# Kernel optimization log

Measured on AMD Instinct MI355X. Metric: run time of the kernel, lower is better.

Reference implementation:

```python
"""Hybrid bidirectional encoder trunk: 2 layers of parallel head groups (Hymba-style).

Each layer computes:
  h   = RMSNorm(x)
  p   = h @ W_in                          single combined projection, columns split as
        [fourier group u (512) | q (8x64) | k (2x64) | v (2x64)]
  yF  = Re(FFT2_{positions, channels}(u)) @ W_f + b_f       (FNet-style Fourier group)
  yA  = windowed GQA (|i-j| <= 128, learned per-head sink logit, QK-norm, RoPE),
        computed over banded 128-query blocks against 384-key bands
  x   = x + concat(RMSNorm(yF), RMSNorm(yA)) @ W_o
  h   = RMSNorm(x)
  x   = x + (silu(g) * u) @ W_down,  [g,u] = DWConv3_centred(h @ W_up)   (ConvFFN)

Inputs: x (BATCH, SEQ, D_MODEL) float32, per-layer parameters stacked on a leading DEPTH axis.
Output: (BATCH, SEQ, D_MODEL).
"""
import math
import jax, jax.numpy as jnp
from jax import lax

D_MODEL = 1024
BATCH = 4
SEQ = 4096
DEPTH = 2

HEAD_DIM = 64
MIX_WIDTH = D_MODEL
FOURIER_WIDTH = MIX_WIDTH // 2
N_HEADS = (MIX_WIDTH - FOURIER_WIDTH) // HEAD_DIM
N_KV_HEADS = 2
KV_GROUP = N_HEADS // N_KV_HEADS
WINDOW = 128
BLOCK = 128
ROPE_THETA = 10000.0
D_FF = 2816
CONV_WIDTH = 3
EPS = 1e-6
Q_COLS = N_HEADS * HEAD_DIM
KV_COLS = N_KV_HEADS * HEAD_DIM
IN_COLS = FOURIER_WIDTH + Q_COLS + 2 * KV_COLS


def rmsnorm(x, g):
    xf = x.astype(jnp.float32)
    y = xf * lax.rsqrt(jnp.mean(xf * xf, axis=-1, keepdims=True) + EPS)
    return (y * g.astype(jnp.float32)).astype(x.dtype)


def rope(x):
    s, d = x.shape[1], x.shape[-1]
    inv_freq = 1.0 / (ROPE_THETA ** (jnp.arange(0, d, 2, dtype=jnp.float32) / d))
    ang = jnp.arange(s, dtype=jnp.float32)[:, None] * inv_freq[None, :]
    cos = jnp.cos(ang)[None, :, None, :]
    sin = jnp.sin(ang)[None, :, None, :]
    xf = x.astype(jnp.float32)
    x1, x2 = xf[..., : d // 2], xf[..., d // 2:]
    return jnp.concatenate([x1 * cos - x2 * sin, x2 * cos + x1 * sin], axis=-1).astype(x.dtype)


def fourier_mix(u, w_f, b_f):
    f = jnp.fft.fft2(u.astype(jnp.float32), axes=(1, 2), norm="ortho").real.astype(u.dtype)
    return f @ w_f + b_f


def windowed_gqa(q, k, v, sink):
    b, s, _, d = q.shape
    nb = s // BLOCK
    qb = q.reshape(b, nb, BLOCK, N_KV_HEADS, KV_GROUP, d)
    pad = ((0, 0), (BLOCK, BLOCK), (0, 0), (0, 0))
    kp, vp = jnp.pad(k, pad), jnp.pad(v, pad)
    kb = jnp.concatenate([kp[:, i * BLOCK: i * BLOCK + s].reshape(b, nb, BLOCK, N_KV_HEADS, d) for i in range(3)], axis=2)
    vb = jnp.concatenate([vp[:, i * BLOCK: i * BLOCK + s].reshape(b, nb, BLOCK, N_KV_HEADS, d) for i in range(3)], axis=2)
    scores = jnp.einsum("bnqkgd,bnjkd->bnkgqj", qb, kb).astype(jnp.float32) / math.sqrt(d)
    blk = jnp.arange(nb)[:, None]
    qpos = blk * BLOCK + jnp.arange(BLOCK)[None, :]
    kpos = blk * BLOCK - BLOCK + jnp.arange(3 * BLOCK)[None, :]
    valid = (kpos[:, None, :] >= 0) & (kpos[:, None, :] < s) & (jnp.abs(qpos[:, :, None] - kpos[:, None, :]) <= WINDOW)
    scores = jnp.where(valid[None, :, None, None], scores, jnp.finfo(jnp.float32).min)
    sink_col = jnp.broadcast_to(sink.astype(jnp.float32).reshape(1, 1, N_KV_HEADS, KV_GROUP, 1, 1), scores.shape[:-1] + (1,))
    probs = jax.nn.softmax(jnp.concatenate([scores, sink_col], axis=-1), axis=-1)[..., :-1]
    out = jnp.einsum("bnkgqj,bnjkd->bnqkgd", probs.astype(v.dtype), vb)
    return out.reshape(b, s, N_HEADS * d)


def dwconv_centred(h, w, bias):
    hp = jnp.pad(h, ((0, 0), (1, 1), (0, 0)))
    return hp[:, :-2] * w[0] + hp[:, 1:-1] * w[1] + hp[:, 2:] * w[2] + bias


def setup_inputs(seed: int = 0) -> dict:
    key = jax.random.key(seed)
    ks = jax.random.split(key, 16)
    f32 = jnp.float32
    res_scale = (2.0 * DEPTH) ** -0.5

    def nrm(k, shape, scale):
        return jax.random.normal(k, shape, f32) * scale

    return {
        "x": nrm(ks[0], (BATCH, SEQ, D_MODEL), 1.0),
        "norm1": 1.0 + nrm(ks[1], (DEPTH, D_MODEL), 0.02),
        "w_in": nrm(ks[2], (DEPTH, D_MODEL, IN_COLS), D_MODEL ** -0.5),
        "w_fourier": nrm(ks[3], (DEPTH, FOURIER_WIDTH, FOURIER_WIDTH), FOURIER_WIDTH ** -0.5),
        "b_fourier": nrm(ks[4], (DEPTH, FOURIER_WIDTH), 0.02),
        "q_norm": 1.0 + nrm(ks[5], (DEPTH, HEAD_DIM), 0.02),
        "k_norm": 1.0 + nrm(ks[6], (DEPTH, HEAD_DIM), 0.02),
        "sink": nrm(ks[7], (DEPTH, N_HEADS), 0.5),
        "g_fourier_out": 1.0 + nrm(ks[8], (DEPTH, FOURIER_WIDTH), 0.02),
        "g_attn_out": 1.0 + nrm(ks[9], (DEPTH, Q_COLS), 0.02),
        "w_o": nrm(ks[10], (DEPTH, MIX_WIDTH, D_MODEL), MIX_WIDTH ** -0.5 * res_scale),
        "norm2": 1.0 + nrm(ks[11], (DEPTH, D_MODEL), 0.02),
        "w_up": nrm(ks[12], (DEPTH, D_MODEL, 2 * D_FF), D_MODEL ** -0.5),
        "conv_w": nrm(ks[13], (DEPTH, CONV_WIDTH, 2 * D_FF), CONV_WIDTH ** -0.5),
        "conv_b": nrm(ks[14], (DEPTH, 2 * D_FF), 0.02),
        "w_down": nrm(ks[15], (DEPTH, D_FF, D_MODEL), D_FF ** -0.5 * res_scale),
    }


def reference(x, norm1, w_in, w_fourier, b_fourier, q_norm, k_norm, sink, g_fourier_out, g_attn_out, w_o, norm2, w_up, conv_w, conv_b, w_down):
    b, s, _ = x.shape
    for l in range(DEPTH):
        h = rmsnorm(x, norm1[l])
        p = h @ w_in[l]
        u = p[..., :FOURIER_WIDTH]
        q = p[..., FOURIER_WIDTH:FOURIER_WIDTH + Q_COLS].reshape(b, s, N_HEADS, HEAD_DIM)
        k = p[..., FOURIER_WIDTH + Q_COLS:FOURIER_WIDTH + Q_COLS + KV_COLS].reshape(b, s, N_KV_HEADS, HEAD_DIM)
        v = p[..., FOURIER_WIDTH + Q_COLS + KV_COLS:].reshape(b, s, N_KV_HEADS, HEAD_DIM)

        y_f = fourier_mix(u, w_fourier[l], b_fourier[l])

        q = rope(rmsnorm(q, q_norm[l]))
        k = rope(rmsnorm(k, k_norm[l]))
        y_a = windowed_gqa(q, k, v, sink[l])

        mix = jnp.concatenate([rmsnorm(y_f, g_fourier_out[l]), rmsnorm(y_a, g_attn_out[l])], axis=-1)
        x = x + mix @ w_o[l]

        h = rmsnorm(x, norm2[l])
        up = dwconv_centred(h @ w_up[l], conv_w[l], conv_b[l])
        gate, val = up[..., :D_FF], up[..., D_FF:]
        x = x + (jax.nn.silu(gate) * val) @ w_down[l]
    return x
```

## Files before the change

kernel.hip:

```cpp
#include <hip/hip_runtime.h>
#include <cstdio>
#include <cstdint>
#include <cmath>
namespace pg8 {
#define PG8_LAS __attribute__((address_space(3)))
typedef unsigned short bf16_t;
typedef short bf16x8 __attribute__((ext_vector_type(8)));
typedef float f32x4 __attribute__((ext_vector_type(4)));
typedef unsigned u32x4 __attribute__((ext_vector_type(4)));
constexpr int BM = 256, BK = 64, HALF = 128, HTB = HALF * BK * 2  , STAGE_BYTES = 8 * HTB, NXCD = 8, WGM = 8;

__host__ __device__ __forceinline__ int lds_byte(int r, int c) { const int st = (r >> 4) * 2 + (c >> 5), rr = r & 15, cc = c & 31, ob = rr * 64 + cc * 2; return st * 1024 + (ob ^ (((ob >> 9) & 1) << 5)); }
__host__ __device__ __forceinline__ void stage_rc(int b, int& R, int& C) { const int st = b / 1024, sb = b % 1024, swz = sb ^ (((sb >> 9) & 1) << 5); R = (st >> 1) * 16 + swz / 64; C = (st & 1) * 32 + (swz % 64) / 2; }
__host__ __device__ __forceinline__ int perm32(int rho) { const int n = rho >> 4, i = rho & 15; return 8 * (i >> 2) + 4 * n + (i & 3); }

struct Unit { int pm, pn; };
struct Gemm { const bf16_t* A; const bf16_t* Bt; int M, N, K; };

struct StaticOrder {
    int nM, nN, nwg, G, c;
    __host__ __device__ void init(int M, int N, int G_, int c_) { nM = M / BM; nN = N / BM; nwg = nM * nN; G = G_; c = c_; }
    __host__ __device__ bool next(int i, Unit& u) const {
        const long L = (long)i * G + c; if (L >= nwg) return false;
        int wgid = (int)L; { const int q = nwg / NXCD, r = nwg % NXCD, xcd = wgid % NXCD, off = wgid / NXCD; wgid = (xcd < r ? xcd * (q + 1) : r * (q + 1) + (xcd - r) * q) + off; }
// ... 65 lines not shown
                        *(u32x4*)(dst + (size_t)row * ld + 8 * fq) = pack8(o1[0], o1[1]);
                        *(u32x4*)(dst + (size_t)row * ld + 32 + 8 * fq) = pack8(o2[0], o2[1]); }
            }
        }
    }
};

template <bool RSCALE, bool BIAS, bool SSQ> struct EpiStd {
    static constexpr bool PERM = true, AFTER_DRAIN = false, HAS_MID = false;
    bf16_t* O; int ldc; const float* SSX; const float* bias; float* SSO; int ssw; int mid_t;
    __device__ __forceinline__ void mid(f32x4 (&)[2][2][4][2], const Unit&, int, int, int, int) const {}
    __device__ __forceinline__ void operator()(const f32x4 (&acc)[2][2][4][2], const Unit& u, int wr, int wc, int fr, int fq) const {
        const int row0 = u.pm * BM + wr * 64 + fr, col0 = u.pn * BM + wc * 32 + 8 * fq;
        f32x4 bv[2][2];
#pragma unroll
        for (int bj = 0; bj < 2; ++bj)
#pragma unroll
            for (int n = 0; n < 2; ++n) bv[bj][n] = BIAS ? *(const f32x4*)(bias + col0 + bj * HALF + 4 * n) : (f32x4){0.f, 0.f, 0.f, 0.f};
#pragma unroll
        for (int ai = 0; ai < 2; ++ai)
#pragma unroll
            for (int m = 0; m < 4; ++m) { const int row = row0 + ai * HALF + m * 16; float s = 1.0f; if (RSCALE) s = rstd_of(sum16(SSX + (size_t)row * 16), 1.0f / 1024.0f);
                float q = 0.f;
#pragma unroll
                for (int bj = 0; bj < 2; ++bj) { const f32x4 v0 = acc[ai][bj][m][0] * s + bv[bj][0], v1 = acc[ai][bj][m][1] * s + bv[bj][1];
                    if (SSQ) q += dot4(v0) + dot4(v1);
                    *(u32x4*)(O + (size_t)row * ldc + col0 + bj * HALF) = pack8(v0, v1); }
                if (SSQ) { q += __shfl_xor(q, 16); q += __shfl_xor(q, 32); if (fq == 0) SSO[(size_t)row * ssw + 4 * u.pn + wc] = q; } }
    }
};

template <bool LSCALE> struct EpiRes {
    static constexpr bool PERM = true, AFTER_DRAIN = false, HAS_MID = LSCALE;
    float* X; bf16_t* XB; float* SSX; const PG8_LAS float* rs_tab; int mid_t;
    __device__ __forceinline__ void mid(f32x4 (&acc)[2][2][4][2], const Unit&, int wr, int, int fr, int) const {
#pragma unroll
        for (int ai = 0; ai < 2; ++ai)
#pragma unroll
            for (int m = 0; m < 4; ++m) { const float f = rs_tab[(ai * HALF + wr * 64 + m * 16 + fr) * 2];
#pragma unroll
                for (int bj = 0; bj < 2; ++bj)
#pragma unroll
                    for (int n = 0; n < 2; ++n) acc[ai][bj][m][n] = acc[ai][bj][m][n] * f; }
    }
    __device__ __forceinline__ void operator()(const f32x4 (&acc)[2][2][4][2], const Unit& u, int wr, int wc, int fr, int fq) const {
        const int row0 = u.pm * BM + wr * 64 + fr, col0 = u.pn * BM + wc * 32 + 8 * fq;
#pragma unroll
        for (int ai = 0; ai < 2; ++ai)
#pragma unroll
            for (int m = 0; m < 4; ++m) { const int row = row0 + ai * HALF + m * 16; float sc = 1.0f; if (LSCALE) sc = rs_tab[(ai * HALF + wr * 64 + m * 16 + fr) * 2 + 1];
                float q = 0.f;
#pragma unroll
                for (int bj = 0; bj < 2; ++bj) { float* xp = X + (size_t)row * 1024 + col0 + bj * HALF;
                    const f32x4 x0 = *(const f32x4*)xp + acc[ai][bj][m][0] * sc, x1 = *(const f32x4*)(xp + 4) + acc[ai][bj][m][1] * sc;
                    *(f32x4*)xp = x0; *(f32x4*)(xp + 4) = x1; q += dot4(x0) + dot4(x1);
                    *(u32x4*)(XB + (size_t)row * 1024 + col0 + bj * HALF) = pack8(x0, x1); }
                q += __shfl_xor(q, 16); q += __shfl_xor(q, 32); if (fq == 0) SSX[(size_t)row * 16 + 4 * u.pn + wc] = q; }
    }
};
struct OneUnit { Unit u; __device__ __forceinline__ bool next(int i, Unit& o) const { if (i != 0) return false; o = u; return true; }
    __device__ __forceinline__ void a_ready(const Unit&) const {} __device__ __forceinline__ void done(const Unit&) const {} };

template <class Epi, class Sched, bool ALIGN_EPI = false, bool SP2 = false>
__device__ __forceinline__ void gemm_phase(PG8_LAS unsigned char* lds, const Gemm g, const Sched& S, const Epi& E) {
    int tid_o = threadIdx.x; asm volatile("" : "+v"(tid_o));
    const int tid = tid_o, wid = __builtin_amdgcn_readfirstlane(tid >> 6), lane = tid & 63, wr = wid >> 2, wc = wid & 3, fr = lane & 15, fq = lane >> 4;
    const int K = g.K, nt = K / BK;
    unsigned voffA[2], voffB[2];
#pragma unroll
    for (int i = 0; i < 2; ++i) { int R, C; stage_rc(tid * 16 + i * 8192, R, C); const int Rb = Epi::PERM ? ((R & ~31) + perm32(R & 31)) : R;
        voffA[i] = (unsigned)(R * K + C) * 2u; voffB[i] = (unsigned)(Rb * K + C) * 2u; }
    const size_t kstep = (size_t)(BK * 2);
    const size_t hstep = (size_t)HALF * K * 2;
    const size_t tstep = 2 * hstep;
    const unsigned ldsw = (unsigned)wid * 1024u;
    const int aoff = lds_byte(wr * 64 + fr, fq * 8), boff = lds_byte(wc * 32 + fr, fq * 8);
#define PG8_SA(b, h) (((b) * 2 + (h)) * HTB)
#define PG8_SB(b, h) ((4 + (b) * 2 + (h)) * HTB)
#define PG8_STAGE(bufoff, gbase, voff) do { _Pragma("unroll") for (int _i = 0; _i < 2; ++_i) \
        __builtin_amdgcn_global_load_lds((const unsigned*)((const char*)(gbase) + (voff)[_i]), (PG8_LAS unsigned*)(lds + (bufoff) + ldsw + _i * 8192), 16, 0, 0); } while (0)
#define PG8_LDA(dst, b, h) do { _Pragma("unroll") for (int m = 0; m < 4; ++m) _Pragma("unroll") for (int k = 0; k < 2; ++k) dst[m][k] = *(const PG8_LAS bf16x8*)(lds + PG8_SA(b, h) + aoff + m * 2048 + k * 1024); } while (0)
#define PG8_LDB(dst, b, h) do { _Pragma("unroll") for (int n = 0; n < 2; ++n) _Pragma("unroll") for (int k = 0; k < 2; ++k) dst[n][k] = *(const PG8_LAS bf16x8*)(lds + PG8_SB(b, h) + boff + n * 2048 + k * 1024); } while (0)
#define PG8_MMA(ai, bj, At, Bt) do { __builtin_amdgcn_s_setprio(1); _Pragma("unroll") for (int m = 0; m < 4; ++m) _Pragma("unroll") for (int n = 0; n < 2; ++n) _Pragma("unroll") for (int k = 0; k < 2; ++k) \
        acc[ai][bj][m][n] = __builtin_amdgcn_mfma_f32_16x16x32_bf16(Bt[n][k], At[m][k], acc[ai][bj][m][n], 0, 0, 0); __builtin_amdgcn_s_setprio(0); } while (0)
#define PG8_WAIT_V(n) asm volatile("s_waitcnt vmcnt(" #n ")" ::: "memory")
#define PG8_WAIT_L(n) asm volatile("s_waitcnt lgkmcnt(" #n ")" ::: "memory")
#define PG8_BAR __builtin_amdgcn_s_barrier()
#define PG8_SCHED __builtin_amdgcn_sched_barrier(0)
    Unit cur, nxt; int ui = 0;
    if (!S.next(0, cur)) return;
// ... 270 lines not shown
#pragma unroll
            for (int mb = 0; mb < 2; ++mb)
#pragma unroll
                for (int r = 0; r < 16; ++r) { const int k2 = 32 * mb + crow(r, hi);
                    const float t = __shfl_xor(as[mb][r], 1); const float x = ac[mb][r] + ((lane & 1) ? -t : t);
                    out[(size_t)(b * 4096 + 64 * k2 + k1) * 1024 + 32 * cb + r32] = (bf16_t)(cvtpk_s(x, 0.f) & 0xffffu); } }
        asm volatile("s_waitcnt lgkmcnt(0)" ::: "memory");
    }
}
#undef SBAR
}

#ifndef PG8_SP2
#define PG8_SP2 true
#endif
#ifndef PG8_ALIGN
#define PG8_ALIGN true
#endif
constexpr int NWAVES = 8;
constexpr int BATCH = 4, SEQ = 4096, D = 1024, M = BATCH * SEQ, DEPTH = 2;
constexpr int FW = 512, NH = 8, HD = 64, INC = 1280, DFF = 2816, UPC = 5632, HALFFF = 1408;
constexpr size_t MiB = 1u << 20;
constexpr size_t WS_CTL = 0, CTL_ZERO_BYTES = 1 * MiB;
constexpr size_t WS_ROPEC = 1 * MiB, WS_ROPES = WS_ROPEC + 512 * 1024, WS_TW = 2 * MiB, WS_DC = WS_TW + 64 * 1024, WS_DS = WS_DC + 16 * 1024;
constexpr size_t WS_GCT = 3 * MiB;
constexpr size_t WS_WIN = 4 * MiB;
constexpr size_t WS_WF = 9 * MiB;
constexpr size_t WS_WO = 10 * MiB;
constexpr size_t WS_WUP = 14 * MiB;
constexpr size_t WS_WDN = 36 * MiB;
constexpr size_t WS_SSX = 47 * MiB;
constexpr size_t WS_XB = 48 * MiB;
constexpr size_t WS_ACT = 80 * MiB;
constexpr size_t WS_UPH = 168 * MiB;
constexpr size_t WS_U = 80 * MiB, WS_Q = 96 * MiB, WS_K = 112 * MiB, WS_V = 116 * MiB, WS_Z = 120 * MiB, WS_W = 152 * MiB, WS_F = 184 * MiB, WS_MIX = 200 * MiB, WS_SSF = 232 * MiB, WS_SSA = WS_SSF + 512 * 1024;
constexpr size_t WS_END = 256 * MiB;
static_assert(WS_UPH + (size_t)M * DFF * 2 == WS_END && WS_ACT + (size_t)M * DFF * 2 == WS_UPH && WS_XB + (size_t)M * D * 2 == WS_ACT, "d_ws map");
constexpr int CW_TMO = 0, CW_CODE = 1;
constexpr int CW_BAR = 4096;
constexpr int RING_OFF = 0, RING_BYTES = 131072;
constexpr int RS_OFF = 133120;
constexpr int LDSCTL_OFF = 139264, MISC_OFF = LDSCTL_OFF + 320;
constexpr int LDS_BYTES = 147456;
static_assert(att::LDS_BYTES <= RS_OFF && RS_OFF + 2048 <= LDSCTL_OFF && MISC_OFF + 128 <= LDS_BYTES, "LDS map");

#define GAS __attribute__((address_space(1)))
#define LAS __attribute__((address_space(3)))
typedef unsigned short bf16;
typedef unsigned v4u __attribute__((ext_vector_type(4)));
typedef float f32x4 __attribute__((ext_vector_type(4)));
typedef GAS unsigned gu32;
#define RLX_AGENT __ATOMIC_RELAXED, __HIP_MEMORY_SCOPE_AGENT
#define LDS_WAIT() asm volatile("s_waitcnt lgkmcnt(0)" ::: "memory")
#define VM_WAIT() asm volatile("s_waitcnt vmcnt(0)" ::: "memory")
__device__ __forceinline__ unsigned f2bf(float f) { unsigned u = __builtin_bit_cast(unsigned, f); return (u + 0x7fffu + ((u >> 16) & 1u)) >> 16; }
__device__ __forceinline__ unsigned pk2(float lo, float hi) { return f2bf(lo) | (f2bf(hi) << 16); }
__device__ __forceinline__ float bflo(unsigned w) { return __uint_as_float(w << 16); }
__device__ __forceinline__ float bfhi(unsigned w) { return __uint_as_float(w & 0xffff0000u); }
#define XB_TMO      128
#define XB_XCNT(j)  (256  + 64 * (j))
#define XB_XSUB(j)  (1280 + 64 * (j))
#define XB_XGEN(j)  (2304 + 64 * (j))
#define XB_TOP      3328
#define XB_TOPGEN   3392
#define XCD_BAR_WORDS 3456
#define XB_SPIN_CAP (1u << 18)

__device__ __forceinline__ unsigned xb_ld(unsigned* p)              { return __hip_atomic_load(p, __ATOMIC_RELAXED, __HIP_MEMORY_SCOPE_AGENT); }
__device__ __forceinline__ unsigned xb_add(unsigned* p, unsigned v) { return __hip_atomic_fetch_add(p, v, __ATOMIC_RELAXED, __HIP_MEMORY_SCOPE_AGENT); }
__device__ __forceinline__ unsigned xb_xcc_id() { return (unsigned)__builtin_amdgcn_s_getreg((3 << 11) | 20) & 0xFu; }
#define XB_SPIN(cond, bar) do { unsigned _sp = 0; while (cond) { __builtin_amdgcn_s_sleep(1); \
    if ((++_sp & 255u) == 0u) { if (xb_ld(&(bar)[XB_TMO])) break; if (_sp > XB_SPIN_CAP) { atomicAdd(&(bar)[XB_TMO], 1u); break; } } } } while (0)

struct XcdBarrier {
    unsigned* bar; unsigned x;
    volatile LAS unsigned* st;
};
// ... 35 lines not shown
            if (og + 1u == (tg + 1u) * nx) xb_add(&bar[XB_TOPGEN], 1u);
            else XB_SPIN(xb_ld(&bar[XB_TOPGEN]) == tg, bar);
            __builtin_amdgcn_fence(__ATOMIC_ACQUIRE, "agent");
            xb_add(&bar[XB_XGEN(b.x)], 1u);
            asm volatile("s_waitcnt vmcnt(0)" ::: "memory");
        } else {
            XB_SPIN(xb_ld(&bar[XB_XGEN(b.x)]) == gen, bar);
            __builtin_amdgcn_fence(__ATOMIC_ACQUIRE, "agent");
            asm volatile("s_waitcnt vmcnt(0)" ::: "memory");
        }
    }
    __syncthreads();
}

struct Args { const float* in[16]; float* out; unsigned char* ws; int ph_lo, ph_hi, li, pad; };

__device__ __forceinline__ float wave_sum(float v) {
#pragma unroll
    for (int o = 1; o < 64; o <<= 1) v += __shfl_xor(v, o);
    return v;
}
__device__ __forceinline__ void tr_item(const float* W, int K, int N, const float* gain, bf16* WT, int out_row0, LAS float* scr, int k0, int n0, int lane) {
#pragma unroll 8
    for (int i = 0; i < 32; ++i) { const int kk = 2 * i + (lane >> 5); const float gv = gain ? gain[k0 + kk] : 1.0f; scr[kk * 33 + (lane & 31)] = W[(size_t)(k0 + kk) * N + n0 + (lane & 31)] * gv; }
    LDS_WAIT(); asm volatile("" ::: "memory");
    const int c = lane & 7;
#pragma unroll
    for (int j = 0; j < 4; ++j) { const int n = (lane >> 3) + 8 * j; const LAS float* s = scr + (8 * c) * 33 + n;
        v4u o; o.x = pk2(s[0 * 33], s[1 * 33]); o.y = pk2(s[2 * 33], s[3 * 33]); o.z = pk2(s[4 * 33], s[5 * 33]); o.w = pk2(s[6 * 33], s[7 * 33]);
        *(GAS v4u*)(WT + (size_t)(out_row0 + n) * K + k0 + 8 * c) = o; }
    LDS_WAIT(); asm volatile("" ::: "memory");
}
__device__ __forceinline__ int win_pos(int n0) { if (n0 < 512) return n0; const int t = n0 - 512, slot = t >> 6, bj = (t >> 5) & 1; return 256 * (2 + (slot >> 2)) + 128 * bj + 32 * (slot & 3); }
__device__ __forceinline__ int wup_pos(int n0) { if (n0 < DFF) { const int hh = n0 / HALFFF; return hh * DFF + (n0 - hh * HALFFF); } const int t = n0 - DFF, hh = t / HALFFF; return hh * DFF + HALFFF + (t - hh * HALFFF); }

struct PArgs { const float *x, *norm1, *w_in, *w_f, *g_f, *g_a, *w_o, *norm2, *w_up, *w_down; float* out; unsigned char* ws; };
__device__ __forceinline__ void p0_prologue(const PArgs& P, LAS unsigned char* lds, int vcu, int G, int wave, int lane, int tid) {
    LAS float* scr = (LAS float*)(lds + RING_OFF + wave * 16384);
    const int gw = vcu * NWAVES + wave, NGW = G * NWAVES;
    unsigned char* ws = P.ws;
    constexpr int I_IN = (D / 64) * (INC / 32), I_F = (FW / 64) * (FW / 32), I_O = (D / 64) * (D / 32), I_UP = (D / 64) * (UPC / 32), I_DN = (DFF / 64) * (D / 32);
    constexpr int I_LAYER = I_IN + I_F + I_O + I_UP + I_DN;
    for (int it = gw; it < DEPTH * I_LAYER; it += NGW) {
        const int l = it / I_LAYER; int r = it - l * I_LAYER;
        if (r < I_IN) { const int nblk = INC / 32, k0 = 64 * (r / nblk), n0 = 32 * (r % nblk);
            tr_item(P.w_in + (size_t)l * D * INC, D, INC, P.norm1 + l * D, (bf16*)(ws + WS_WIN) + (size_t)l * INC * D, win_pos(n0), scr, k0, n0, lane); continue; } r -= I_IN;
        if (r < I_F) { const int nblk = FW / 32, k0 = 64 * (r / nblk), n0 = 32 * (r % nblk);
            tr_item(P.w_f + (size_t)l * FW * FW, FW, FW, nullptr, (bf16*)(ws + WS_WF) + (size_t)l * FW * FW, n0, scr, k0, n0, lane); continue; } r -= I_F;
        if (r < I_O) { const int nblk = D / 32, k0 = 64 * (r / nblk), n0 = 32 * (r % nblk);
            const float* gain = (k0 < FW) ? (P.g_f + l * FW) : (P.g_a + l * FW - FW);
            tr_item(P.w_o + (size_t)l * D * D, D, D, gain, (bf16*)(ws + WS_WO) + (size_t)l * D * D, n0, scr, k0, n0, lane); continue; } r -= I_O;
        if (r < I_UP) { const int nblk = UPC / 32, k0 = 64 * (r / nblk), n0 = 32 * (r % nblk);
            tr_item(P.w_up + (size_t)l * D * UPC, D, UPC, P.norm2 + l * D, (bf16*)(ws + WS_WUP) + (size_t)l * UPC * D, wup_pos(n0), scr, k0, n0, lane); continue; } r -= I_UP;
        { const int nblk = D / 32, k0 = 64 * (r / nblk), n0 = 32 * (r % nblk);
            tr_item(P.w_down + (size_t)l * DFF * D, DFF, D, nullptr, (bf16*)(ws + WS_WDN) + (size_t)l * D * DFF, n0, scr, k0, n0, lane); }
    }
    const int gt = vcu * (NWAVES * 64) + tid, NGT = G * NWAVES * 64;
    { float* rc = (float*)(ws + WS_ROPEC); float* rs = (float*)(ws + WS_ROPES);
      for (int i = gt; i < SEQ * 32; i += NGT) { const int pos = i >> 5, f = i & 31; const float inv_freq = 1.0f / powf(10000.0f, (float)(2 * f) / 64.0f); const float ang = (float)pos * inv_freq;
          float s, c; sincosf(ang, &s, &c); rc[i] = c; rs[i] = s; } }
    { float* tw = (float*)(ws + WS_TW);
      for (int i = gt; i < 64 * 64; i += NGT) { const int s2 = i >> 6, k1 = i & 63; const float a = (float)((k1 * s2) & 4095) * (2.0f / 4096.0f); tw[2 * i] = cospif(a); tw[2 * i + 1] = sinpif(a); } }
    { bf16* dc = (bf16*)(ws + WS_DC); bf16* ds = (bf16*)(ws + WS_DS);
      for (int i = gt; i < 64 * 64; i += NGT) { const int a = i >> 6, b2 = i & 63; const float t = (float)((a * b2) & 63) * (2.0f / 64.0f); dc[i] = (bf16)f2bf(cospif(t) * 0.125f); ds[i] = (bf16)f2bf(sinpif(t) * 0.125f); } }
    { bf16* gct = (bf16*)(ws + WS_GCT);
      const float sc = 0.04419417382415922f;
      for (int i = gt; i < FW * FW; i += NGT) { const int n = i >> 9, c = i & 511; const float t = (float)((c * n) & 511) * (2.0f / 512.0f);
          ((unsigned*)gct)[i] = pk2(cospif(t) * sc, sinpif(t) * sc); } }
    for (int m = gw; m < M; m += NGW) {
        const GAS f32x4* xr = (const GAS f32x4*)(P.x + (size_t)m * D) + lane; GAS f32x4* orow = (GAS f32x4*)(P.out + (size_t)m * D) + lane;
        GAS unsigned long long* o8 = (GAS unsigned long long*)((bf16*)(ws + WS_XB) + (size_t)m * D) + lane;
        float s = 0.f;
#pragma unroll
        for (int j = 0; j < 4; ++j) { const f32x4 v = xr[64 * j]; orow[64 * j] = v; s += (v.x * v.x + v.y * v.y) + (v.z * v.z + v.w * v.w);
            o8[64 * j] = (unsigned long long)pk2(v.x, v.y) | ((unsigned long long)pk2(v.z, v.w) << 32); }
        s += __shfl_xor(s, 1); s += __shfl_xor(s, 2);
        if ((lane & 3) == 0) ((float*)(ws + WS_SSX))[(size_t)m * 16 + (lane >> 2)] = s;
    }
}

__device__ __forceinline__ void act_phase(const bf16* UPH, bf16* ACT, const float* cw  , const float* cb  , int hh, int vcu, int G, int tid) {
    constexpr int NCG = HALFFF / 8;
    constexpr int RCH = 16;
    const int sub = tid / NCG, cg = tid - sub * NCG;
    if (sub >= 2) return;
    const int c0 = 8 * cg, gcol = HALFFF * hh + c0, vcol = DFF + HALFFF * hh + c0;
    float wg[3][8], wv[3][8], bg[8], bv[8];
#pragma unroll
    for (int t = 0; t < 3; ++t)
#pragma unroll
        for (int e = 0; e < 8; ++e) { wg[t][e] = cw[t * UPC + gcol + e]; wv[t][e] = cw[t * UPC + vcol + e]; }
#pragma unroll
    for (int e = 0; e < 8; ++e) { bg[e] = cb[gcol + e]; bv[e] = cb[vcol + e]; }
    for (int ch = 2 * vcu + sub; ch < M / RCH; ch += 2 * G) {
        const int r0 = ch * RCH;
        float pg[8], pvv[8], cg_[8], cv_[8];
        { const bool ok = (r0 & (SEQ - 1)) != 0;
          v4u a = {0u, 0u, 0u, 0u}, b = {0u, 0u, 0u, 0u};
          if (ok) { a = *(const v4u*)(UPH + (size_t)(r0 - 1) * DFF + c0); b = *(const v4u*)(UPH + (size_t)(r0 - 1) * DFF + HALFFF + c0); }
#pragma unroll
          for (int t = 0; t < 4; ++t) { pg[2 * t] = bflo(a[t]); pg[2 * t + 1] = bfhi(a[t]); pvv[2 * t] = bflo(b[t]); pvv[2 * t + 1] = bfhi(b[t]); } }
        { const v4u a = *(const v4u*)(UPH + (size_t)r0 * DFF + c0), b = *(const v4u*)(UPH + (size_t)r0 * DFF + HALFFF + c0);
#pragma unroll
          for (int t = 0; t < 4; ++t) { cg_[2 * t] = bflo(a[t]); cg_[2 * t + 1] = bfhi(a[t]); cv_[2 * t] = bflo(b[t]); cv_[2 * t + 1] = bfhi(b[t]); } }
#pragma unroll 4
        for (int r = r0; r < r0 + RCH; ++r) {
            const bool ok = ((r + 1) & (SEQ - 1)) != 0;
            v4u a = {0u, 0u, 0u, 0u}, b = {0u, 0u, 0u, 0u};
            if (ok) { a = *(const v4u*)(UPH + (size_t)(r + 1) * DFF + c0); b = *(const v4u*)(UPH + (size_t)(r + 1) * DFF + HALFFF + c0); }
            float ng[8], nv[8];
#pragma unroll
            for (int t = 0; t < 4; ++t) { ng[2 * t] = bflo(a[t]); ng[2 * t + 1] = bfhi(a[t]); nv[2 * t] = bflo(b[t]); nv[2 * t + 1] = bfhi(b[t]); }
            float o[8];
#pragma unroll
            for (int e = 0; e < 8; ++e) { const float gt_ = bg[e] + wg[0][e] * pg[e] + wg[1][e] * cg_[e] + wg[2][e] * ng[e]; const float vt = bv[e] + wv[0][e] * pvv[e] + wv[1][e] * cv_[e] + wv[2][e] * nv[e];
                o[e] = gt_ / (1.0f + __expf(-gt_)) * vt; pg[e] = cg_[e]; cg_[e] = ng[e]; pvv[e] = cv_[e]; cv_[e] = nv[e]; }
            v4u w; w.x = pk2(o[0], o[1]); w.y = pk2(o[2], o[3]); w.z = pk2(o[4], o[5]); w.w = pk2(o[6], o[7]);
            *(v4u*)(ACT + (size_t)r * DFF + HALFFF * hh + c0) = w;
        }
    }
}

constexpr int PH_PER_LAYER = 11, N_PHASES = 1 + DEPTH * PH_PER_LAYER;
typedef __attribute__((address_space(4))) const Args CArgs;
#define KARGS(A) CArgs* A = (CArgs*)__builtin_amdgcn_kernarg_segment_ptr(); asm volatile("" : "+s"(A))
#define OPAQUE_TID(t) int t = threadIdx.x; asm volatile("" : "+v"(t))
__global__ void __launch_bounds__(NWAVES * 64, 2) mk_fwd(Args args_unused) {
    extern __shared__ __attribute__((aligned(16))) unsigned char lds[];
    LAS unsigned char* ldsl = (LAS unsigned char*)lds;
    const int G = gridDim.x; int vcu; { const int bx = blockIdx.x; vcu = (G % 8 == 0) ? (bx % 8) * (G / 8) + bx / 8 : bx; }
    XcdBarrier bar; int lo, hi;
    { KARGS(A); OPAQUE_TID(tid);
      for (int u = tid; u < (LDS_BYTES - LDSCTL_OFF) / 4; u += NWAVES * 64) ((LAS unsigned*)(ldsl + LDSCTL_OFF))[u] = 0u;
      __syncthreads();
      bar = xcd_barrier_post((unsigned*)(A->ws + WS_CTL) + CW_BAR + A->li * XCD_BAR_WORDS, (volatile LAS unsigned*)(ldsl + MISC_OFF) + 8);
      lo = A->ph_lo; hi = A->ph_hi; }
#define IN(k) (lo <= (k) && (k) < hi)
#define SEAM(k) do { if (IN((k) + 1)) xcd_barrier(bar); } while (0)

    if (IN(0)) { KARGS(A); OPAQUE_TID(tid); const int lane = tid & 63, wave = __builtin_amdgcn_readfirstlane(tid >> 6);
        PArgs P{A->in[0], A->in[1], A->in[2], A->in[3], A->in[8], A->in[9], A->in[10], A->in[11], A->in[12], A->in[15], A->out, A->ws}; p0_prologue(P, ldsl, vcu, G, wave, lane, tid); SEAM(0); }

#pragma unroll 1
    for (int l = 0; l < DEPTH; ++l) {
        const int pb = 1 + l * PH_PER_LAYER;
        if (IN(pb + 0)) { KARGS(A); unsigned char* ws = A->ws;
            pg8::Gemm g{(const bf16*)(ws + WS_XB), (const bf16*)(ws + WS_WIN) + (size_t)l * INC * D, M, INC, D}; pg8::StaticOrder S; S.init(M, INC, G, (int)blockIdx.x);
            pg8::EpiIn E{(bf16*)(ws + WS_U), (bf16*)(ws + WS_Q), (bf16*)(ws + WS_K), (bf16*)(ws + WS_V), (const float*)(ws + WS_SSX), (const float*)(ws + WS_ROPEC), (const float*)(ws + WS_ROPES), A->in[5] + l * HD, A->in[6] + l * HD, att::C2, -1};
            pg8::gemm_phase<pg8::EpiIn, pg8::StaticOrder, PG8_ALIGN, PG8_SP2>(ldsl + RING_OFF, g, S, E);
            SEAM(pb + 0);
        }
        if (IN(pb + 1)) { KARGS(A); unsigned char* ws = A->ws;
            att::attn_phase((char*)lds, (const bf16*)(ws + WS_Q), (const bf16*)(ws + WS_K), (const bf16*)(ws + WS_V), (bf16*)(ws + WS_MIX), (float*)(ws + WS_SSA), A->in[7] + l * NH, A->in[5] + l * HD, A->in[6] + l * HD, vcu, G);
            att::dft_phase<1>((char*)lds, (const bf16*)(ws + WS_U), (void*)(ws + WS_Z), (const bf16*)(ws + WS_DC), (const bf16*)(ws + WS_DS), (const float*)(ws + WS_TW), vcu, G);
            SEAM(pb + 1);
        }
        if (IN(pb + 2)) { KARGS(A); unsigned char* ws = A->ws;
            att::dft_phase<2>((char*)lds, (const bf16*)(ws + WS_Z), (void*)(ws + WS_W), (const bf16*)(ws + WS_DC), (const bf16*)(ws + WS_DS), (const float*)(ws + WS_TW), vcu, G);
            SEAM(pb + 2);
        }
        if (IN(pb + 3)) { KARGS(A); unsigned char* ws = A->ws;
            pg8::Gemm g{(const bf16*)(ws + WS_W), (const bf16*)(ws + WS_GCT), M, FW, D}; pg8::StaticOrder S; S.init(M, FW, G, (int)blockIdx.x);
            typedef pg8::EpiStd<false, false, false> E_t; E_t E{(bf16*)(ws + WS_F), FW, nullptr, nullptr, nullptr, 0, -1};
            pg8::gemm_phase<E_t, pg8::StaticOrder, PG8_ALIGN, PG8_SP2>(ldsl + RING_OFF, g, S, E);
            SEAM(pb + 3);
        }
        if (IN(pb + 4)) { KARGS(A); unsigned char* ws = A->ws;
            pg8::Gemm g{(const bf16*)(ws + WS_F), (const bf16*)(ws + WS_WF) + (size_t)l * FW * FW, M, FW, FW}; pg8::StaticOrder S; S.init(M, FW, G, (int)blockIdx.x);
            typedef pg8::EpiStd<false, true, true> E_t; E_t E{(bf16*)(ws + WS_MIX), D, nullptr, A->in[4] + l * FW, (float*)(ws + WS_SSF), 8, -1};
            pg8::gemm_phase<E_t, pg8::StaticOrder, PG8_ALIGN, PG8_SP2>(ldsl + RING_OFF, g, S, E);
            SEAM(pb + 4);
        }
        if (IN(pb + 5)) { KARGS(A); unsigned char* ws = A->ws;
            pg8::StaticOrder S; S.init(M, D, G, (int)blockIdx.x);
            LAS float* rs_tab = (LAS float*)(ldsl + RS_OFF);
            pg8::Unit u;
            for (int i = 0; S.next(i, u); ++i) {
                { OPAQUE_TID(tid); const int row = tid >> 1, which = tid & 1; const float* sp = (const float*)(ws + (which ? WS_SSA : WS_SSF)) + (size_t)(u.pm * 256 + row) * 8;
                  const f32x4 a = *(const f32x4*)sp, b = *(const f32x4*)(sp + 4); const float ss = ((a[0] + a[1]) + (a[2] + a[3])) + ((b[0] + b[1]) + (b[2] + b[3]));
                  const float r = 1.0f / sqrtf(ss * (1.0f / 512.0f) + 1e-6f); const float ro = __shfl_xor(r, 1);
                  if (which == 0) rs_tab[row * 2] = r / ro; else rs_tab[row * 2 + 1] = r; }
                LDS_WAIT(); __syncthreads();
                pg8::Gemm g{(const bf16*)(ws + WS_MIX), (const bf16*)(ws + WS_WO) + (size_t)l * D * D, M, D, D}; pg8::OneUnit S1{u};
                typedef pg8::EpiRes<true> E_t; E_t E{A->out, (bf16*)(ws + WS_XB), (float*)(ws + WS_SSX), rs_tab, 8};
                pg8::gemm_phase<E_t, pg8::OneUnit, false, PG8_SP2>(ldsl + RING_OFF, g, S1, E);
                __syncthreads();
            }
            SEAM(pb + 5);
        }
#pragma unroll 1
        for (int hh = 0; hh < 2; ++hh) {
            if (IN(pb + 6 + 2 * hh)) { KARGS(A); unsigned char* ws = A->ws;
                pg8::Gemm g{(const bf16*)(ws + WS_XB), (const bf16*)(ws + WS_WUP) + (size_t)l * UPC * D + (size_t)hh * DFF * D, M, DFF, D}; pg8::StaticOrder S; S.init(M, DFF, G, (int)blockIdx.x);
                typedef pg8::EpiStd<true, false, false> E_t; E_t E{(bf16*)(ws + WS_UPH), DFF, (const float*)(ws + WS_SSX), nullptr, nullptr, 0, -1};
                pg8::gemm_phase<E_t, pg8::StaticOrder, PG8_ALIGN, PG8_SP2>(ldsl + RING_OFF, g, S, E);
                SEAM(pb + 6 + 2 * hh);
            }
            if (IN(pb + 7 + 2 * hh)) { KARGS(A); unsigned char* ws = A->ws; OPAQUE_TID(tid);
                act_phase((const bf16*)(ws + WS_UPH), (bf16*)(ws + WS_ACT), A->in[13] + (size_t)l * 3 * UPC, A->in[14] + (size_t)l * UPC, hh, vcu, G, tid);
                SEAM(pb + 7 + 2 * hh);
            }
        }
        if (IN(pb + 10)) { KARGS(A); unsigned char* ws = A->ws;
            pg8::Gemm g{(const bf16*)(ws + WS_ACT), (const bf16*)(ws + WS_WDN) + (size_t)l * D * DFF, M, D, DFF}; pg8::StaticOrder S; S.init(M, D, G, (int)blockIdx.x);
            typedef pg8::EpiRes<false> E_t; E_t E{A->out, (bf16*)(ws + WS_XB), (float*)(ws + WS_SSX), nullptr, -1};
            pg8::gemm_phase<E_t, pg8::StaticOrder, PG8_ALIGN, PG8_SP2>(ldsl + RING_OFF, g, S, E);
            SEAM(pb + 10);
        }
    }
#undef IN
#undef SEAM
}

extern "C" void kernel_launch(void* const* d_in, const int* in_sizes, int n_in, void* d_out, int out_size, void* d_ws, size_t ws_size, hipStream_t stream) {
    static int grid = 0;
    if (grid == 0) {
        if (n_in != 16 || in_sizes[0] != M * D || out_size != M * D || ws_size < WS_END) { fprintf(stderr, "kernel_launch: unexpected shapes (n_in %d, in0 %d, out %d, ws %zu); nothing launched\n", n_in, n_in > 0 ? in_sizes[0] : -1, out_size, ws_size); grid = -1; return; }
        int dev = 0, cus = 0, per_cu = 0;
        if (hipGetDevice(&dev) != hipSuccess || hipDeviceGetAttribute(&cus, hipDeviceAttributeMultiprocessorCount, dev) != hipSuccess) { grid = -1; return; }
        if (hipFuncSetAttribute((const void*)mk_fwd, hipFuncAttributeMaxDynamicSharedMemorySize, LDS_BYTES) != hipSuccess) { fprintf(stderr, "kernel_launch: hipFuncSetAttribute failed\n"); grid = -1; return; }
        if (hipOccupancyMaxActiveBlocksPerMultiprocessor(&per_cu, (const void*)mk_fwd, NWAVES * 64, LDS_BYTES) != hipSuccess || per_cu < 1) { fprintf(stderr, "kernel_launch: occupancy query says %d blocks per CU; nothing launched\n", per_cu); (void)hipGetLastError(); grid = -1; return; }
        grid = cus;
    }
    if (grid < 0) return;
    (void)hipMemsetAsync((char*)d_ws + WS_CTL, 0, CTL_ZERO_BYTES, stream);
    Args a{};
    for (int i = 0; i < 16; ++i) a.in[i] = (const float*)d_in[i];
    a.out = (float*)d_out; a.ws = (unsigned char*)d_ws;
#ifndef MK_CUTS
    a.ph_lo = 0; a.ph_hi = N_PHASES; a.li = 0;
    hipLaunchKernelGGL(mk_fwd, dim3(grid), dim3(NWAVES * 64), LDS_BYTES, stream, a);
#else
    { const int cuts[] = {MK_CUTS}; const int nc = (int)(sizeof(cuts) / sizeof(int)); int lo = 0;
      for (int li = 0; li <= nc; ++li) { const int hi = li < nc ? cuts[li] : N_PHASES; a.ph_lo = lo; a.ph_hi = hi; a.li = li; hipLaunchKernelGGL(mk_fwd, dim3(grid), dim3(NWAVES * 64), LDS_BYTES, stream, a); lo = hi; } }
#endif
}
```

Before: 1.413 ms.

## Fuse depthwise conv and SiLU gating into the up-projection GEMM epilogue

The up-projection becomes one GEMM over all 5632 columns, with weights interleaved so each 256-wide tile holds matching gate and value columns. Its epilogue applies the RMS scale, computes the 3-tap depthwise conv along rows using DPP lane rotations and LDS for tile-internal boundaries, applies SiLU gating, and writes bf16 activations directly. Each tile's edge rows are saved to a global halo buffer, and a small fixup pass before the down GEMM recomputes the first and last row of each tile. This removes the bf16 up-projection intermediate, the separate activation phases and three grid-wide seams per layer, at the cost of a heavier epilogue, more LDS and an extra halo round trip.

```diff
diff --git a/kernel.hip b/kernel.hip
--- a/kernel.hip
+++ b/kernel.hip
@@ -121,7 +121,7 @@
 
 template <bool LSCALE> struct EpiRes {
     static constexpr bool PERM = true, AFTER_DRAIN = false, HAS_MID = LSCALE;
-    float* X; bf16_t* XB; float* SSX; const PG8_LAS float* rs_tab; int mid_t;
+    const float* Xin; float* X; bf16_t* XB; float* SSX; const PG8_LAS float* rs_tab; int mid_t;
     __device__ __forceinline__ void mid(f32x4 (&acc)[2][2][4][2], const Unit&, int wr, int, int fr, int) const {
 #pragma unroll
         for (int ai = 0; ai < 2; ++ai)
@@ -140,11 +140,93 @@
             for (int m = 0; m < 4; ++m) { const int row = row0 + ai * HALF + m * 16; float sc = 1.0f; if (LSCALE) sc = rs_tab[(ai * HALF + wr * 64 + m * 16 + fr) * 2 + 1];
                 float q = 0.f;
 #pragma unroll
-                for (int bj = 0; bj < 2; ++bj) { float* xp = X + (size_t)row * 1024 + col0 + bj * HALF;
-                    const f32x4 x0 = *(const f32x4*)xp + acc[ai][bj][m][0] * sc, x1 = *(const f32x4*)(xp + 4) + acc[ai][bj][m][1] * sc;
+                for (int bj = 0; bj < 2; ++bj) { float* xp = X + (size_t)row * 1024 + col0 + bj * HALF; const float* xi = Xin + (size_t)row * 1024 + col0 + bj * HALF;
+                    const f32x4 x0 = *(const f32x4*)xi + acc[ai][bj][m][0] * sc, x1 = *(const f32x4*)(xi + 4) + acc[ai][bj][m][1] * sc;
                     *(f32x4*)xp = x0; *(f32x4*)(xp + 4) = x1; q += dot4(x0) + dot4(x1);
                     *(u32x4*)(XB + (size_t)row * 1024 + col0 + bj * HALF) = pack8(x0, x1); }
                 q += __shfl_xor(q, 16); q += __shfl_xor(q, 32); if (fq == 0) SSX[(size_t)row * 16 + 4 * u.pn + wc] = q; }
+    }
+};
+
+__device__ __forceinline__ float dpp_ror1(float x) { return __builtin_bit_cast(float, __builtin_amdgcn_update_dpp(0, __builtin_bit_cast(int, x), 0x121, 0xf, 0xf, false)); }
+__device__ __forceinline__ float dpp_ror15(float x) { return __builtin_bit_cast(float, __builtin_amdgcn_update_dpp(0, __builtin_bit_cast(int, x), 0x12F, 0xf, 0xf, false)); }
+__device__ __forceinline__ f32x4 ror1_4(const f32x4 v) { return (f32x4){dpp_ror1(v[0]), dpp_ror1(v[1]), dpp_ror1(v[2]), dpp_ror1(v[3])}; }
+__device__ __forceinline__ f32x4 ror15_4(const f32x4 v) { return (f32x4){dpp_ror15(v[0]), dpp_ror15(v[1]), dpp_ror15(v[2]), dpp_ror15(v[3])}; }
+__device__ __forceinline__ f32x4 sel4(bool c, const f32x4 a, const f32x4 b) { return (f32x4){c ? a[0] : b[0], c ? a[1] : b[1], c ? a[2] : b[2], c ? a[3] : b[3]}; }
+struct EpiUpConv {
+    static constexpr bool PERM = true, AFTER_DRAIN = false, HAS_MID = false;
+    bf16_t* ACT; const float* SSX; const float* cw; const float* cb; float* HALO; PG8_LAS float* HT; int mid_t;
+    __device__ __forceinline__ void mid(f32x4 (&)[2][2][4][2], const Unit&, int, int, int, int) const {}
+    __device__ __forceinline__ void operator()(f32x4 (&acc)[2][2][4][2], const Unit& u, int wr, int wc, int fr_in, int fq_in) const {
+        int fr = fr_in, fq = fq_in; asm volatile("" : "+v"(fr), "+v"(fq));
+        const int row0 = u.pm * BM + wr * 64 + fr, tcol = wc * 32 + 8 * fq;
+#pragma unroll
+        for (int ai = 0; ai < 2; ++ai)
+#pragma unroll
+            for (int m = 0; m < 4; ++m) { const float s = rstd_of(sum16(SSX + (size_t)(row0 + ai * HALF + m * 16) * 16), 1.0f / 1024.0f);
+#pragma unroll
+                for (int bj = 0; bj < 2; ++bj)
+#pragma unroll
+                    for (int n = 0; n < 2; ++n) acc[ai][bj][m][n] = acc[ai][bj][m][n] * s;
+                if (m & 1) asm volatile("" ::: "memory"); }
+        PG8_LAS float* H2 = HT + 2048;
+        { const int lane_ = fq * 16 + fr; PG8_LAS float* dump = HT + 3584 + lane_ * 4;
+#pragma unroll
+          for (int ai = 0; ai < 2; ++ai) { const int rho = 2 * ai + wr;
+              PG8_LAS float* pf = (fr == 0) ? HT + (rho * 2 + 0) * 256 + tcol : dump; PG8_LAS float* pl = (fr == 15) ? HT + (rho * 2 + 1) * 256 + tcol : dump;
+#pragma unroll
+              for (int bj = 0; bj < 2; ++bj)
+#pragma unroll
+                  for (int n = 0; n < 2; ++n) { *(PG8_LAS f32x4*)(pf + ((fr == 0) ? 128 * bj + 4 * n : 0)) = acc[ai][bj][0][n]; *(PG8_LAS f32x4*)(pl + ((fr == 15) ? 128 * bj + 4 * n : 0)) = acc[ai][bj][3][n]; } }
+          const bool s1 = (wr == 0) && (fr == 1), s254 = (wr == 1) && (fr == 14);
+          PG8_LAS float* p1 = s1 ? H2 + tcol : dump; PG8_LAS float* p254 = s254 ? H2 + 256 + tcol : dump;
+#pragma unroll
+          for (int bj = 0; bj < 2; ++bj)
+#pragma unroll
+              for (int n = 0; n < 2; ++n) { *(PG8_LAS f32x4*)(p1 + (s1 ? 128 * bj + 4 * n : 0)) = acc[0][bj][0][n]; *(PG8_LAS f32x4*)(p254 + (s254 ? 128 * bj + 4 * n : 0)) = acc[1][bj][3][n]; } }
+        PG8_LAS float* LW = HT + 2560;
+        { const int tid = (wr * 4 + wc) * 64 + fq * 16 + fr;
+#pragma unroll
+          for (int k = 0; k < 2; ++k) { const int idx = tid + 512 * k, r = idx >> 8, t = idx & 255, col = (t >> 7) * 2816 + u.pn * 128 + (t & 127); LW[idx] = r < 3 ? cw[r * 5632 + col] : cb[col]; } }
+        asm volatile("s_waitcnt lgkmcnt(0)" ::: "memory"); __builtin_amdgcn_s_barrier(); asm volatile("" ::: "memory");
+        const auto act_rsrc = __builtin_amdgcn_make_buffer_rsrc(ACT, 0, 16384 * 2816 * 2, 0x00020000);
+        const unsigned act_voff = (unsigned)((row0 * 2816 + u.pn * 128 + tcol) * 2);
+        const bool e0 = fr == 0, e15 = fr == 15;
+#pragma unroll
+        for (int ai = 0; ai < 2; ++ai) { const int rho = 2 * ai + wr;
+            unsigned pk0[4][2];
+#pragma unroll
+            for (int n = 0; n < 2; ++n) {
+                f32x4 cv0[4];
+#pragma unroll
+                for (int bj = 0; bj < 2; ++bj) { const PG8_LAS float* lw = LW + 128 * bj + tcol + 4 * n;
+                    const f32x4 w0 = *(const PG8_LAS f32x4*)lw, w1 = *(const PG8_LAS f32x4*)(lw + 256), w2 = *(const PG8_LAS f32x4*)(lw + 512), bb = *(const PG8_LAS f32x4*)(lw + 768);
+                    const int rp = rho > 0 ? rho - 1 : 0, rn_ = rho < 3 ? rho + 1 : 3;
+                    const f32x4 hp = *(const PG8_LAS f32x4*)(HT + (rp * 2 + 1) * 256 + 128 * bj + tcol + 4 * n), hn = *(const PG8_LAS f32x4*)(HT + (rn_ * 2 + 0) * 256 + 128 * bj + tcol + 4 * n);
+                    f32x4 redge = hp, lcur = ror15_4(acc[ai][bj][0][n]);
+#pragma unroll
+                    for (int m = 0; m < 4; ++m) { const f32x4 x = acc[ai][bj][m][n];
+                        const f32x4 r = ror1_4(x); const f32x4 lnext = (m < 3) ? ror15_4(acc[ai][bj][m < 3 ? m + 1 : 3][n]) : hn;
+                        const f32x4 pv_ = sel4(e0, redge, r), nx = sel4(e15, lnext, lcur);
+                        const f32x4 c = bb + w0 * pv_ + w1 * x + w2 * nx;
+                        redge = r; lcur = lnext; __builtin_amdgcn_sched_barrier(0);
+                        if (bj == 0) cv0[m] = c;
+                        else { f32x4 o;
+#pragma unroll
+                            for (int e = 0; e < 4; ++e) { const float g = cv0[m][e]; o[e] = g * __builtin_amdgcn_rcpf(1.0f + __builtin_amdgcn_exp2f(-1.4426950408889634f * g)) * c[e]; }
+                            const unsigned p0 = cvtpk(o[0], o[1]), p1 = cvtpk(o[2], o[3]);
+                            if (n == 0) { pk0[m][0] = p0; pk0[m][1] = p1; }
+                            else { u32x4 w; w.x = pk0[m][0]; w.y = pk0[m][1]; w.z = p0; w.w = p1;
+                                __builtin_amdgcn_raw_buffer_store_b128(w, act_rsrc, act_voff, (ai * HALF + m * 16) * 2816 * 2, 0); } } }
+                }
+                asm volatile("" ::: "memory"); __builtin_amdgcn_sched_barrier(0);
+            }
+        }
+        { const int tid = (wr * 4 + wc) * 64 + fq * 16 + fr;
+#pragma unroll
+          for (int k = 0; k < 2; ++k) { const int idx = tid + 512 * k, r = idx >> 8, t = idx & 255;
+              const PG8_LAS float* src = (r == 0) ? HT + t : (r == 1) ? H2 + t : (r == 2) ? H2 + 256 + t : HT + (3 * 2 + 1) * 256 + t;
+              HALO[(size_t)(u.pm * 4 + r) * 5632 + u.pn * 256 + t] = *src; } }
     }
 };
 struct OneUnit { Unit u; __device__ __forceinline__ bool next(int i, Unit& o) const { if (i != 0) return false; o = u; return true; }
@@ -481,17 +563,17 @@
 constexpr size_t WS_SSX = 47 * MiB;
 constexpr size_t WS_XB = 48 * MiB;
 constexpr size_t WS_ACT = 80 * MiB;
-constexpr size_t WS_UPH = 168 * MiB;
+constexpr size_t WS_HALO = 168 * MiB;
 constexpr size_t WS_U = 80 * MiB, WS_Q = 96 * MiB, WS_K = 112 * MiB, WS_V = 116 * MiB, WS_Z = 120 * MiB, WS_W = 152 * MiB, WS_F = 184 * MiB, WS_MIX = 200 * MiB, WS_SSF = 232 * MiB, WS_SSA = WS_SSF + 512 * 1024;
 constexpr size_t WS_END = 256 * MiB;
-static_assert(WS_UPH + (size_t)M * DFF * 2 == WS_END && WS_ACT + (size_t)M * DFF * 2 == WS_UPH && WS_XB + (size_t)M * D * 2 == WS_ACT, "d_ws map");
+static_assert(WS_ACT + (size_t)M * DFF * 2 == WS_HALO && WS_HALO + (size_t)64 * 4 * UPC * 4 <= WS_END && WS_XB + (size_t)M * D * 2 == WS_ACT, "d_ws map");
 constexpr int CW_TMO = 0, CW_CODE = 1;
 constexpr int CW_BAR = 4096;
 constexpr int RING_OFF = 0, RING_BYTES = 131072;
 constexpr int RS_OFF = 133120;
-constexpr int LDSCTL_OFF = 139264, MISC_OFF = LDSCTL_OFF + 320;
-constexpr int LDS_BYTES = 147456;
-static_assert(att::LDS_BYTES <= RS_OFF && RS_OFF + 2048 <= LDSCTL_OFF && MISC_OFF + 128 <= LDS_BYTES, "LDS map");
+constexpr int LDSCTL_OFF = 149504, MISC_OFF = LDSCTL_OFF + 320;
+constexpr int LDS_BYTES = 153600;
+static_assert(att::LDS_BYTES <= RS_OFF && RS_OFF + 15360 <= LDSCTL_OFF && MISC_OFF + 128 <= LDS_BYTES, "LDS map");
 
 #define GAS __attribute__((address_space(1)))
 #define LAS __attribute__((address_space(3)))
@@ -593,7 +675,7 @@
     LDS_WAIT(); asm volatile("" ::: "memory");
 }
 __device__ __forceinline__ int win_pos(int n0) { if (n0 < 512) return n0; const int t = n0 - 512, slot = t >> 6, bj = (t >> 5) & 1; return 256 * (2 + (slot >> 2)) + 128 * bj + 32 * (slot & 3); }
-__device__ __forceinline__ int wup_pos(int n0) { if (n0 < DFF) { const int hh = n0 / HALFFF; return hh * DFF + (n0 - hh * HALFFF); } const int t = n0 - DFF, hh = t / HALFFF; return hh * DFF + HALFFF + (t - hh * HALFFF); }
+__device__ __forceinline__ int wup_pos(int n0) { if (n0 < DFF) return 256 * (n0 >> 7) + (n0 & 127); const int t = n0 - DFF; return 256 * (t >> 7) + 128 + (t & 127); }
 
 struct PArgs { const float *x, *norm1, *w_in, *w_f, *g_f, *g_a, *w_o, *norm2, *w_up, *w_down; float* out; unsigned char* ws; };
 __device__ __forceinline__ void p0_prologue(const PArgs& P, LAS unsigned char* lds, int vcu, int G, int wave, int lane, int tid) {
@@ -629,60 +711,35 @@
       for (int i = gt; i < FW * FW; i += NGT) { const int n = i >> 9, c = i & 511; const float t = (float)((c * n) & 511) * (2.0f / 512.0f);
           ((unsigned*)gct)[i] = pk2(cospif(t) * sc, sinpif(t) * sc); } }
     for (int m = gw; m < M; m += NGW) {
-        const GAS f32x4* xr = (const GAS f32x4*)(P.x + (size_t)m * D) + lane; GAS f32x4* orow = (GAS f32x4*)(P.out + (size_t)m * D) + lane;
+        const GAS f32x4* xr = (const GAS f32x4*)(P.x + (size_t)m * D) + lane;
         GAS unsigned long long* o8 = (GAS unsigned long long*)((bf16*)(ws + WS_XB) + (size_t)m * D) + lane;
         float s = 0.f;
 #pragma unroll
-        for (int j = 0; j < 4; ++j) { const f32x4 v = xr[64 * j]; orow[64 * j] = v; s += (v.x * v.x + v.y * v.y) + (v.z * v.z + v.w * v.w);
+        for (int j = 0; j < 4; ++j) { const f32x4 v = xr[64 * j]; ((GAS f32x4*)(P.out + (size_t)m * D) + lane)[64 * j] = v; s += (v.x * v.x + v.y * v.y) + (v.z * v.z + v.w * v.w);
             o8[64 * j] = (unsigned long long)pk2(v.x, v.y) | ((unsigned long long)pk2(v.z, v.w) << 32); }
         s += __shfl_xor(s, 1); s += __shfl_xor(s, 2);
         if ((lane & 3) == 0) ((float*)(ws + WS_SSX))[(size_t)m * 16 + (lane >> 2)] = s;
     }
 }
 
-__device__ __forceinline__ void act_phase(const bf16* UPH, bf16* ACT, const float* cw  , const float* cb  , int hh, int vcu, int G, int tid) {
-    constexpr int NCG = HALFFF / 8;
-    constexpr int RCH = 16;
-    const int sub = tid / NCG, cg = tid - sub * NCG;
-    if (sub >= 2) return;
-    const int c0 = 8 * cg, gcol = HALFFF * hh + c0, vcol = DFF + HALFFF * hh + c0;
-    float wg[3][8], wv[3][8], bg[8], bv[8];
-#pragma unroll
-    for (int t = 0; t < 3; ++t)
-#pragma unroll
-        for (int e = 0; e < 8; ++e) { wg[t][e] = cw[t * UPC + gcol + e]; wv[t][e] = cw[t * UPC + vcol + e]; }
-#pragma unroll
-    for (int e = 0; e < 8; ++e) { bg[e] = cb[gcol + e]; bv[e] = cb[vcol + e]; }
-    for (int ch = 2 * vcu + sub; ch < M / RCH; ch += 2 * G) {
-        const int r0 = ch * RCH;
-        float pg[8], pvv[8], cg_[8], cv_[8];
-        { const bool ok = (r0 & (SEQ - 1)) != 0;
-          v4u a = {0u, 0u, 0u, 0u}, b = {0u, 0u, 0u, 0u};
-          if (ok) { a = *(const v4u*)(UPH + (size_t)(r0 - 1) * DFF + c0); b = *(const v4u*)(UPH + (size_t)(r0 - 1) * DFF + HALFFF + c0); }
-#pragma unroll
-          for (int t = 0; t < 4; ++t) { pg[2 * t] = bflo(a[t]); pg[2 * t + 1] = bfhi(a[t]); pvv[2 * t] = bflo(b[t]); pvv[2 * t + 1] = bfhi(b[t]); } }
-        { const v4u a = *(const v4u*)(UPH + (size_t)r0 * DFF + c0), b = *(const v4u*)(UPH + (size_t)r0 * DFF + HALFFF + c0);
-#pragma unroll
-          for (int t = 0; t < 4; ++t) { cg_[2 * t] = bflo(a[t]); cg_[2 * t + 1] = bfhi(a[t]); cv_[2 * t] = bflo(b[t]); cv_[2 * t + 1] = bfhi(b[t]); } }
-#pragma unroll 4
-        for (int r = r0; r < r0 + RCH; ++r) {
-            const bool ok = ((r + 1) & (SEQ - 1)) != 0;
-            v4u a = {0u, 0u, 0u, 0u}, b = {0u, 0u, 0u, 0u};
-            if (ok) { a = *(const v4u*)(UPH + (size_t)(r + 1) * DFF + c0); b = *(const v4u*)(UPH + (size_t)(r + 1) * DFF + HALFFF + c0); }
-            float ng[8], nv[8];
-#pragma unroll
-            for (int t = 0; t < 4; ++t) { ng[2 * t] = bflo(a[t]); ng[2 * t + 1] = bfhi(a[t]); nv[2 * t] = bflo(b[t]); nv[2 * t + 1] = bfhi(b[t]); }
-            float o[8];
-#pragma unroll
-            for (int e = 0; e < 8; ++e) { const float gt_ = bg[e] + wg[0][e] * pg[e] + wg[1][e] * cg_[e] + wg[2][e] * ng[e]; const float vt = bv[e] + wv[0][e] * pvv[e] + wv[1][e] * cv_[e] + wv[2][e] * nv[e];
-                o[e] = gt_ / (1.0f + __expf(-gt_)) * vt; pg[e] = cg_[e]; cg_[e] = ng[e]; pvv[e] = cv_[e]; cv_[e] = nv[e]; }
-            v4u w; w.x = pk2(o[0], o[1]); w.y = pk2(o[2], o[3]); w.z = pk2(o[4], o[5]); w.w = pk2(o[6], o[7]);
-            *(v4u*)(ACT + (size_t)r * DFF + HALFFF * hh + c0) = w;
-        }
-    }
-}
-
-constexpr int PH_PER_LAYER = 11, N_PHASES = 1 + DEPTH * PH_PER_LAYER;
+__device__ __forceinline__ void act_fixup(const float* HALO, bf16* ACT, const float* cw, const float* cb, int pm, int tid) {
+    for (int idx = tid; idx < 2 * DFF; idx += NWAVES * 64) {
+        const int which = idx >= DFF ? 1 : 0, c = idx - which * DFF;
+        const int pos = 256 * (c >> 7) + (c & 127);
+        const float* hc = HALO + (size_t)(pm * 4) * UPC + pos;
+        float pg, pv_, cg, cv, ng, nv;
+        if (which == 0) { const bool ok = (pm & 15) != 0; const float* hp = HALO + (size_t)((pm - 1) * 4 + 3) * UPC + pos;
+            pg = ok ? hp[0] : 0.f; pv_ = ok ? hp[128] : 0.f; cg = hc[0]; cv = hc[128]; ng = hc[UPC]; nv = hc[UPC + 128]; }
+        else { const bool ok = (pm & 15) != 15; const float* hn = HALO + (size_t)((pm + 1) * 4) * UPC + pos;
+            pg = hc[2 * UPC]; pv_ = hc[2 * UPC + 128]; cg = hc[3 * UPC]; cv = hc[3 * UPC + 128]; ng = ok ? hn[0] : 0.f; nv = ok ? hn[128] : 0.f; }
+        const float g = cb[c] + cw[c] * pg + cw[UPC + c] * cg + cw[2 * UPC + c] * ng;
+        const float v = cb[DFF + c] + cw[DFF + c] * pv_ + cw[UPC + DFF + c] * cv + cw[2 * UPC + DFF + c] * nv;
+        const float o = g / (1.0f + __expf(-g)) * v;
+        ACT[(size_t)(pm * 256 + which * 255) * DFF + c] = (bf16)f2bf(o);
+    }
+}
+
+constexpr int PH_PER_LAYER = 8, N_PHASES = 1 + DEPTH * PH_PER_LAYER;
 typedef __attribute__((address_space(4))) const Args CArgs;
 #define KARGS(A) CArgs* A = (CArgs*)__builtin_amdgcn_kernarg_segment_ptr(); asm volatile("" : "+s"(A))
 #define OPAQUE_TID(t) int t = threadIdx.x; asm volatile("" : "+v"(t))
@@ -743,30 +800,26 @@
                   if (which == 0) rs_tab[row * 2] = r / ro; else rs_tab[row * 2 + 1] = r; }
                 LDS_WAIT(); __syncthreads();
                 pg8::Gemm g{(const bf16*)(ws + WS_MIX), (const bf16*)(ws + WS_WO) + (size_t)l * D * D, M, D, D}; pg8::OneUnit S1{u};
-                typedef pg8::EpiRes<true> E_t; E_t E{A->out, (bf16*)(ws + WS_XB), (float*)(ws + WS_SSX), rs_tab, 8};
+                typedef pg8::EpiRes<true> E_t; E_t E{(const float*)A->out, A->out, (bf16*)(ws + WS_XB), (float*)(ws + WS_SSX), rs_tab, 8};
                 pg8::gemm_phase<E_t, pg8::OneUnit, false, PG8_SP2>(ldsl + RING_OFF, g, S1, E);
                 __syncthreads();
             }
             SEAM(pb + 5);
         }
-#pragma unroll 1
-        for (int hh = 0; hh < 2; ++hh) {
-            if (IN(pb + 6 + 2 * hh)) { KARGS(A); unsigned char* ws = A->ws;
-                pg8::Gemm g{(const bf16*)(ws + WS_XB), (const bf16*)(ws + WS_WUP) + (size_t)l * UPC * D + (size_t)hh * DFF * D, M, DFF, D}; pg8::StaticOrder S; S.init(M, DFF, G, (int)blockIdx.x);
-                typedef pg8::EpiStd<true, false, false> E_t; E_t E{(bf16*)(ws + WS_UPH), DFF, (const float*)(ws + WS_SSX), nullptr, nullptr, 0, -1};
-                pg8::gemm_phase<E_t, pg8::StaticOrder, PG8_ALIGN, PG8_SP2>(ldsl + RING_OFF, g, S, E);
-                SEAM(pb + 6 + 2 * hh);
-            }
-            if (IN(pb + 7 + 2 * hh)) { KARGS(A); unsigned char* ws = A->ws; OPAQUE_TID(tid);
-                act_phase((const bf16*)(ws + WS_UPH), (bf16*)(ws + WS_ACT), A->in[13] + (size_t)l * 3 * UPC, A->in[14] + (size_t)l * UPC, hh, vcu, G, tid);
-                SEAM(pb + 7 + 2 * hh);
-            }
-        }
-        if (IN(pb + 10)) { KARGS(A); unsigned char* ws = A->ws;
-            pg8::Gemm g{(const bf16*)(ws + WS_ACT), (const bf16*)(ws + WS_WDN) + (size_t)l * D * DFF, M, D, DFF}; pg8::StaticOrder S; S.init(M, D, G, (int)blockIdx.x);
-            typedef pg8::EpiRes<false> E_t; E_t E{A->out, (bf16*)(ws + WS_XB), (float*)(ws + WS_SSX), nullptr, -1};
+        if (IN(pb + 6)) { KARGS(A); unsigned char* ws = A->ws;
+            pg8::Gemm g{(const bf16*)(ws + WS_XB), (const bf16*)(ws + WS_WUP) + (size_t)l * UPC * D, M, UPC, D}; pg8::StaticOrder S; S.init(M, UPC, G, (int)blockIdx.x);
+            pg8::EpiUpConv E{(bf16*)(ws + WS_ACT), (const float*)(ws + WS_SSX), A->in[13] + (size_t)l * 3 * UPC, A->in[14] + (size_t)l * UPC, (float*)(ws + WS_HALO), (LAS float*)(ldsl + RS_OFF), -1};
+            pg8::gemm_phase<pg8::EpiUpConv, pg8::StaticOrder, true, PG8_SP2>(ldsl + RING_OFF, g, S, E);
+            SEAM(pb + 6);
+        }
+        if (IN(pb + 7)) { KARGS(A); unsigned char* ws = A->ws;
+            pg8::StaticOrder S; S.init(M, D, G, (int)blockIdx.x);
+            { OPAQUE_TID(tid); pg8::Unit u; for (int i = 0; S.next(i, u); ++i) act_fixup((const float*)(ws + WS_HALO), (bf16*)(ws + WS_ACT), A->in[13] + (size_t)l * 3 * UPC, A->in[14] + (size_t)l * UPC, u.pm, tid); }
+            VM_WAIT(); __syncthreads();
+            pg8::Gemm g{(const bf16*)(ws + WS_ACT), (const bf16*)(ws + WS_WDN) + (size_t)l * D * DFF, M, D, DFF};
+            typedef pg8::EpiRes<false> E_t; E_t E{A->out, A->out, (bf16*)(ws + WS_XB), (float*)(ws + WS_SSX), nullptr, -1};
             pg8::gemm_phase<E_t, pg8::StaticOrder, PG8_ALIGN, PG8_SP2>(ldsl + RING_OFF, g, S, E);
-            SEAM(pb + 10);
+            SEAM(pb + 7);
         }
     }
 #undef IN
```

Measured after the change: 1.301 ms. -7.9%, faster.
